# Kernel tuning notes

Hardware: AMD Instinct MI355X
Metric: run time of the kernel (lower is better)

The kernel has to match this reference:

```python
import jax, jax.numpy as jnp
from jax import lax
import numpy as np

D_MODEL = 1024
BATCH = 16
SEQ = 256
DEPTH = 2
DEC_BATCH = 8
DEC_SEQ = 1024
PAST_LEN = 256

GRID_W = 64
LRU_W = 1024
LRU_BLOCKS = 16
LRU_BW = LRU_W // LRU_BLOCKS
CONV_W = 4
LRU_C = 8.0
N_HEADS = 16
N_KV = 4
HEAD_DIM = 64
Q_W = N_HEADS * HEAD_DIM
KV_W = N_KV * HEAD_DIM
ROPE_BASE = 10000.0
Q_BLOCK = 128
POOL_WINDOWS = (2, 4, 8, 16)
POOL_W = 1024
POOL_G = POOL_W // 4
D_FF = 3 * D_MODEL
FFN_CONV_W = 3
N_BRANCH = 3
IN_SIZES = (LRU_W, LRU_W, Q_W, KV_W, KV_W, POOL_W, N_BRANCH * D_MODEL)
IN_COLS = 2 * LRU_W + Q_W + 2 * KV_W + POOL_W + N_BRANCH * D_MODEL
EPS = 1e-6


F32 = jnp.float32


def rmsnorm(x, g):
    xf = x.astype(F32)
    y = xf * lax.rsqrt(jnp.mean(xf * xf, axis=-1, keepdims=True) + EPS)
    return (y * g.astype(F32)).astype(x.dtype)


def modulation(cond, w, b):
    return jax.nn.silu(cond) @ w + b


def dwconv(x, w, b):
    width = w.shape[0]
    left = (width - 1) // 2
    S = x.shape[1]
    xp = jnp.pad(x, ((0, 0), (left, width - 1 - left), (0, 0)))
    out = b
    for k in range(width):
        out = out + xp[:, k:k + S] * w[k]
    return out


def _lin_combine(left, right):
    a_l, b_l = left
    a_r, b_r = right
    return a_l * a_r, a_r * b_l + b_r


def rglru(x, w_r, b_r, w_i, b_i, lam, h0, reverse):
    B, S, W = x.shape
    xb = x.reshape(B, S, LRU_BLOCKS, LRU_BW)
    r = jax.nn.sigmoid(jnp.einsum('bsnk,nkj->bsnj', xb, w_r).reshape(B, S, W) + b_r)
    i = jax.nn.sigmoid(jnp.einsum('bsnk,nkj->bsnj', xb, w_i).reshape(B, S, W) + b_i)
    log_a = (LRU_C * r.astype(F32)) * jax.nn.log_sigmoid(lam.astype(F32))
    a = jnp.exp(log_a)
    u = jnp.sqrt(-jnp.expm1(2.0 * log_a)) * (i * x).astype(F32)
    if h0 is not None:
        edge = S - 1 if reverse else 0
        u = u.at[:, edge].add(a[:, edge] * h0.astype(F32))
    _, h = lax.associative_scan(_lin_combine, (a, u), axis=1, reverse=reverse)
    final = h[:, 0] if reverse else h[:, -1]
    return h.astype(x.dtype), final.astype(x.dtype)


def rope2d(x):
    S = x.shape[1]
    rows = S // GRID_W
    row = np.repeat(np.arange(rows), GRID_W).astype(np.float32)
    col = np.tile(np.arange(GRID_W), rows).astype(np.float32)
    half = HEAD_DIM // 2
    quarter = half // 2
    inv = (ROPE_BASE ** (-np.arange(quarter, dtype=np.float32) / quarter)).astype(np.float32)

    def rot(xh, pos):
        ang = jnp.asarray(pos[:, None] * inv[None, :])
        cos = jnp.cos(ang)[None, :, None, :].astype(x.dtype)
        sin = jnp.sin(ang)[None, :, None, :].astype(x.dtype)
        x1, x2 = xh[..., :quarter], xh[..., quarter:]
        return jnp.concatenate([x1 * cos - x2 * sin, x1 * sin + x2 * cos], axis=-1)

    return jnp.concatenate([rot(x[..., :half], row), rot(x[..., half:], col)], axis=-1)


def attend(q, k, v):
    B, Sq = q.shape[0], q.shape[1]
    G = N_HEADS // N_KV
    nb = Sq // Q_BLOCK
    scale = HEAD_DIM ** -0.5
    qb = q.reshape(B, nb, Q_BLOCK, N_KV, G, HEAD_DIM).transpose(1, 0, 2, 3, 4, 5)
    kf = k.astype(F32)

    def block(qi):
        s = jnp.einsum('bqkgd,bskd->bkgqs', qi.astype(F32), kf) * scale
        p = jax.nn.softmax(s, axis=-1)
        return jnp.einsum('bkgqs,bskd->bqkgd', p.astype(v.dtype), v)

    o = lax.map(block, qb)
    return o.transpose(1, 0, 2, 3, 4, 5).reshape(B, Sq, Q_W)


def pool_mixer(u, w_pool, scale):
    B, S, C = u.shape
    uf = u.astype(F32)
    cs = jnp.pad(jnp.cumsum(uf, axis=1), ((0, 0), (1, 0), (0, 0)))
    t = np.arange(S)
    outs = []
    for g, w in enumerate(POOL_WINDOWS):
        lo = np.clip(t - w // 2, 0, S)
        hi = np.clip(t - w // 2 + w, 0, S)
        sl = slice(g * POOL_G, (g + 1) * POOL_G)
        csg = cs[..., sl]
        cnt = jnp.asarray((hi - lo).astype(np.float32))[None, :, None]
        mean = (csg[:, hi] - csg[:, lo]) / cnt
        d = (mean - uf[..., sl]).astype(u.dtype)
        outs.append(d @ w_pool[g])
    return jnp.concatenate(outs, axis=-1) * scale


def mixers(h, p, ctx):
    B, S, _ = h.shape
    splits = [int(s) for s in np.cumsum(IN_SIZES)[:-1]]
    xr, yr, q, k, v, up, gl = jnp.split(h @ p['w_in'], splits, axis=-1)
    xr = dwconv(xr, p['conv_w'], p['conv_b'])
    h0f = None if ctx is None else ctx[2][:, 0]
    h0b = None if ctx is None else ctx[2][:, 1]
    hf, sf = rglru(xr, p['w_rg'][0], p['b_rg'][0], p['w_ig'][0], p['b_ig'][0], p['lru_lambda'][0], h0f, False)
    hb, sb = rglru(xr, p['w_rg'][1], p['b_rg'][1], p['w_ig'][1], p['b_ig'][1], p['lru_lambda'][1], h0b, True)
    branch_a = ((hf + hb) * jax.nn.gelu(yr)) @ p['w_br_a']
    q = rmsnorm(q.reshape(B, S, N_HEADS, HEAD_DIM), p['q_norm_g'])
    k = rmsnorm(k.reshape(B, S, N_KV, HEAD_DIM), p['k_norm_g'])
    v = v.reshape(B, S, N_KV, HEAD_DIM)
    if ctx is None:
        o = attend(q, k, v)
    else:
        o = attend(rope2d(q), jnp.concatenate([ctx[0], rope2d(k)], axis=1), jnp.concatenate([ctx[1], v], axis=1))
    branch_b = o @ p['w_br_b']
    branch_c = pool_mixer(up, p['w_pool'], p['pool_scale']) @ p['w_br_c']
    ga, gb, gc = jnp.split(jax.nn.sigmoid(gl + p['b_gate']), N_BRANCH, axis=-1)
    out = (ga * branch_a + gb * branch_b + gc * branch_c) @ p['w_o']
    new_ctx = (k, v, jnp.stack([sf, sb], axis=1)) if ctx is None else None
    return out, new_ctx


def conv_ffn(h, p):
    z = dwconv(h @ p['w_up'], p['ffn_conv_w'], p['ffn_conv_b'])
    g, val = jnp.split(z, 2, axis=-1)
    return (jax.nn.silu(g) * val) @ p['w_down']


def trunk_block(x, mod, p, ctx):
    sh1, sc1, g1, sh2, sc2, g2 = jnp.split(mod, 6, axis=-1)
    h = rmsnorm(x, p['norm1_g']) * (1.0 + sc1) + sh1
    mix, new_ctx = mixers(h, p, ctx)
    x = x + g1 * mix
    h = rmsnorm(x, p['norm2_g']) * (1.0 + sc2) + sh2
    x = x + g2 * conv_ffn(h, p)
    return x, new_ctx


def setup_inputs(seed: int = 0) -> dict:
    key = jax.random.key(seed)
    ks = jax.random.split(key, 40)
    D = D_MODEL

    def nrm(k, shape, s):
        return jax.random.normal(k, shape, F32) * s

    lam_p = jax.random.uniform(ks[14], (DEPTH, 2, LRU_W), F32, minval=0.9, maxval=0.999)
    return {
        'x_prompt': nrm(ks[0], (BATCH, SEQ, D), 1.0),
        'x_sample': nrm(ks[1], (DEC_BATCH, DEC_SEQ, D), 1.0),
        'cache_k': nrm(ks[2], (DEC_BATCH, DEPTH, PAST_LEN, N_KV, HEAD_DIM), 1.0),
        'cache_v': nrm(ks[3], (DEC_BATCH, DEPTH, PAST_LEN, N_KV, HEAD_DIM), 1.0),
        'state_lru': nrm(ks[4], (DEC_BATCH, DEPTH, 2, LRU_W), 0.5),
        'c': nrm(ks[5], (DEC_BATCH, D), 1.0),
        'c_ctx': nrm(ks[6], (D,), 1.0),
        'norm1_g': 1.0 + nrm(ks[7], (DEPTH, D), 0.02),
        'norm2_g': 1.0 + nrm(ks[8], (DEPTH, D), 0.02),
        'w_mod': nrm(ks[9], (DEPTH, D, 6 * D), 0.5 * D ** -0.5),
        'b_mod': nrm(ks[10], (DEPTH, 6 * D), 0.01),
        'w_in': nrm(ks[11], (DEPTH, D, IN_COLS), D ** -0.5),
        'b_gate': nrm(ks[12], (DEPTH, N_BRANCH * D), 0.01),
        'conv_w': nrm(ks[13], (DEPTH, CONV_W, LRU_W), CONV_W ** -0.5),
        'conv_b': nrm(ks[15], (DEPTH, LRU_W), 0.01),
        'w_rg': nrm(ks[16], (DEPTH, 2, LRU_BLOCKS, LRU_BW, LRU_BW), LRU_BW ** -0.5),
        'b_rg': nrm(ks[17], (DEPTH, 2, LRU_W), 0.01),
        'w_ig': nrm(ks[18], (DEPTH, 2, LRU_BLOCKS, LRU_BW, LRU_BW), LRU_BW ** -0.5),
        'b_ig': nrm(ks[19], (DEPTH, 2, LRU_W), 0.01),
        'lru_lambda': jnp.log(lam_p) - jnp.log1p(-lam_p),
        'q_norm_g': 1.0 + nrm(ks[20], (DEPTH, HEAD_DIM), 0.02),
        'k_norm_g': 1.0 + nrm(ks[21], (DEPTH, HEAD_DIM), 0.02),
        'w_pool': nrm(ks[22], (DEPTH, 4, POOL_G, POOL_G), POOL_G ** -0.5),
        'pool_scale': 1.0 + nrm(ks[23], (DEPTH, POOL_W), 0.02),
        'w_br_a': nrm(ks[24], (DEPTH, LRU_W, D), LRU_W ** -0.5),
        'w_br_b': nrm(ks[25], (DEPTH, Q_W, D), Q_W ** -0.5),
        'w_br_c': nrm(ks[26], (DEPTH, POOL_W, D), POOL_W ** -0.5),
        'w_o': nrm(ks[27], (DEPTH, D, D), D ** -0.5),
        'w_up': nrm(ks[28], (DEPTH, D, 2 * D_FF), D ** -0.5),
        'ffn_conv_w': nrm(ks[29], (DEPTH, FFN_CONV_W, 2 * D_FF), FFN_CONV_W ** -0.5),
        'ffn_conv_b': nrm(ks[30], (DEPTH, 2 * D_FF), 0.01),
        'w_down': nrm(ks[31], (DEPTH, D_FF, D), D_FF ** -0.5),
        'final_norm_g': 1.0 + nrm(ks[32], (D,), 0.02),
    }


def reference(x_prompt, x_sample, cache_k, cache_v, state_lru, c, c_ctx,
              norm1_g, norm2_g, w_mod, b_mod, w_in, b_gate, conv_w, conv_b,
              w_rg, b_rg, w_ig, b_ig, lru_lambda, q_norm_g, k_norm_g,
              w_pool, pool_scale, w_br_a, w_br_b, w_br_c, w_o,
              w_up, ffn_conv_w, ffn_conv_b, w_down, final_norm_g):
    xp = x_prompt
    xs = x_sample
    new_k, new_v, new_s = [], [], []
    for l in range(DEPTH):
        p = dict(norm1_g=norm1_g[l], norm2_g=norm2_g[l], w_in=w_in[l], b_gate=b_gate[l],
                 conv_w=conv_w[l], conv_b=conv_b[l], w_rg=w_rg[l], b_rg=b_rg[l],
                 w_ig=w_ig[l], b_ig=b_ig[l], lru_lambda=lru_lambda[l],
                 q_norm_g=q_norm_g[l], k_norm_g=k_norm_g[l], w_pool=w_pool[l],
                 pool_scale=pool_scale[l], w_br_a=w_br_a[l], w_br_b=w_br_b[l],
                 w_br_c=w_br_c[l], w_o=w_o[l], w_up=w_up[l], ffn_conv_w=ffn_conv_w[l],
                 ffn_conv_b=ffn_conv_b[l], w_down=w_down[l])
        mod_ctx = modulation(c_ctx, w_mod[l], b_mod[l])[None, None, :]
        mod_lat = modulation(c, w_mod[l], b_mod[l])[:, None, :]
        xp, (kc, vc, sc) = trunk_block(xp, mod_ctx, p, None)
        new_k.append(kc)
        new_v.append(vc)
        new_s.append(sc)
        xs, _ = trunk_block(xs, mod_lat, p, (cache_k[:, l], cache_v[:, l], state_lru[:, l]))
    y_prompt = rmsnorm(xp, final_norm_g)
    y_sample = rmsnorm(xs, final_norm_g)
    new_cache_k = jnp.stack(new_k, axis=1)
    new_cache_v = jnp.stack(new_v, axis=1)
    new_state_lru = jnp.stack(new_s, axis=1)
    return (y_prompt, y_sample, new_cache_k, new_cache_v, new_state_lru)
```

## Files before the change

kernel.hip:

```cpp
#include <hip/hip_runtime.h>
#include <hip/hip_cooperative_groups.h>
#include <cstdio>
namespace cg = cooperative_groups;

#define LAS __attribute__((address_space(3)))
#define DI __device__ __forceinline__
typedef unsigned short bf16_t;
typedef short bf16x8 __attribute__((ext_vector_type(8)));
typedef float f32x4 __attribute__((ext_vector_type(4)));
typedef float f32x16 __attribute__((ext_vector_type(16)));
typedef unsigned u32x4 __attribute__((ext_vector_type(4)));
typedef unsigned u32x2 __attribute__((ext_vector_type(2)));
typedef float f32x2_t __attribute__((ext_vector_type(2)));
typedef __bf16 bfx2 __attribute__((ext_vector_type(2)));

constexpr int MT = 12288, MCTX = 4096, DM = 1024;
constexpr size_t SLOT_E = (size_t)MT * 1024;
constexpr size_t SLOT_B = SLOT_E * 2;
constexpr size_t OFF_SLOTS = 0;
constexpr size_t OFF_KRAW = 8 * SLOT_B;
constexpr size_t OFF_VRAW = OFF_KRAW + (size_t)MT * 256 * 2;
constexpr size_t OFF_CK = OFF_VRAW + (size_t)MT * 256 * 2;
constexpr size_t OFF_VT = OFF_CK + (size_t)8 * 256 * 256 * 2;
constexpr size_t VT_LAT_E = (size_t)16 * 4 * 64 * 256;
// ... 360 lines not shown
    __syncthreads();
    if (threadIdx.x == 0) {
        unsigned* bar = (unsigned*)(p.ws() + OFF_BAR); const unsigned x = xb_xcc_id();
        volatile LAS unsigned* st = (volatile LAS unsigned*)(LAS unsigned char*)(shm + 131072);
        __builtin_amdgcn_s_waitcnt(0);
        unsigned nloc = st[0], nx = st[1];
        if (nloc == 0u) { xcd_barrier_complete(bar, x, nloc, nx); st[0] = nloc; st[1] = nx; }
        const unsigned old = xb_add(&bar[XB_XSUB(x)], 1u);
        const unsigned gen = old / nloc;
        if (old + 1u == (gen + 1u) * nloc) {
            __builtin_amdgcn_fence(__ATOMIC_RELEASE, "agent");
            asm volatile("s_waitcnt vmcnt(0)" ::: "memory");
            const unsigned og = xb_add(&bar[XB_TOP], 1u);
            const unsigned tg = og / nx;
            if (og + 1u == (tg + 1u) * nx) xb_add(&bar[XB_TOPGEN], 1u);
            else XB_SPIN(xb_ld(&bar[XB_TOPGEN]) == tg, bar);
            __builtin_amdgcn_fence(__ATOMIC_ACQUIRE, "agent");
            xb_add(&bar[XB_XGEN(x)], 1u);
            asm volatile("s_waitcnt vmcnt(0)" ::: "memory");
        } else {
            XB_SPIN(xb_ld(&bar[XB_XGEN(x)]) == gen, bar);
            __builtin_amdgcn_fence(__ATOMIC_ACQUIRE, "agent");
            asm volatile("s_waitcnt vmcnt(0)" ::: "memory");
        }
    }
    __syncthreads();
}

struct EpiResidNorm {
    static constexpr bool PERM = false, MERGE = false, AFTER_DRAIN = true;
    float* x; const float* modl; int gate_off; int mode; const float* gam; const float* modn; int sh_off, sc_off; bf16_t* dst; float* rss; unsigned* cnt; unsigned* bar; float* rsl;
    DI void fused(AccT& acc, const Unit& u, int wr, int wc, int fr, int fq) const {
        const int row0 = u.pm * 256 + wr * 64 + fr, col0 = u.pn * 256 + wc * 32 + 4 * fq;
        const int mrow = mod_row(u.pm * 256);
        const float* gp = modl + (size_t)mrow * 6144 + gate_off + col0;
        { f32x4 gv[2][2];
#pragma unroll
          for (int bj = 0; bj < 2; ++bj)
#pragma unroll
              for (int n = 0; n < 2; ++n) gv[bj][n] = *(const f32x4*)(gp + bj * 128 + n * 16);
          const float* xp = x + (size_t)row0 * 1024 + col0;
#pragma unroll
          for (int ai = 0; ai < 2; ++ai)
#pragma unroll
              for (int m = 0; m < 4; ++m) {
                  asm volatile("" : "+v"(xp));
                  float sq = 0.f;
#pragma unroll
                  for (int bj = 0; bj < 2; ++bj)
#pragma unroll
                      for (int n = 0; n < 2; ++n) { f32x4 xv = *(const f32x4*)(xp + bj * 128 + n * 16); xv += gv[bj][n] * acc[ai][bj][m][n]; acc[ai][bj][m][n] = xv; sq += xv[0] * xv[0] + xv[1] * xv[1] + xv[2] * xv[2] + xv[3] * xv[3]; }
                  sq += __shfl_xor(sq, 16); sq += __shfl_xor(sq, 32);
                  if (fq == 0) __hip_atomic_store(&rss[(size_t)(row0 + ai * 128 + m * 16) * 16 + u.pn * 4 + wc], sq, __ATOMIC_RELAXED, __HIP_MEMORY_SCOPE_AGENT);
                  xp += (m == 3 ? (128 - 48) : 16) * 1024;
              } }
        asm volatile("s_waitcnt vmcnt(0)" ::: "memory");
        __syncthreads();
        if (threadIdx.x == 0) { (void)xb_add(&cnt[u.pm], 1u); XB_SPIN(xb_ld(&cnt[u.pm]) < 4u, bar); }
        __syncthreads();
        float rs[2][4];
        { const int L = fq * 16 + fr; float* rw = rsl + (wr * 4 + wc) * 128;
#pragma unroll
          for (int ai = 0; ai < 2; ++ai) { const float* rp = rss + (size_t)(u.pm * 256 + ai * 128 + wr * 64 + L) * 16;
              float t = 0.f;
#pragma unroll
              for (int q = 0; q < 8; ++q) { const unsigned long long w = __hip_atomic_load((const unsigned long long*)rp + q, __ATOMIC_RELAXED, __HIP_MEMORY_SCOPE_AGENT); t += __uint_as_float((unsigned)w) + __uint_as_float((unsigned)(w >> 32)); }
              rw[ai * 64 + L] = rsqrtf(t * (1.0f / 1024.0f) + 1e-6f); }
#pragma unroll
          for (int ai = 0; ai < 2; ++ai)
#pragma unroll
              for (int m = 0; m < 4; ++m) rs[ai][m] = rw[ai * 64 + 16 * m + fr]; }
        { const float* mn = modn + (size_t)mrow * 6144 + col0;
          f32x4 ms[2][2], sh[2][2];
#pragma unroll
          for (int bj = 0; bj < 2; ++bj)
#pragma unroll
              for (int n = 0; n < 2; ++n) { const int cc = bj * 128 + n * 16; ms[bj][n] = *(const f32x4*)(gam + col0 + cc); sh[bj][n] = (f32x4){0.f, 0.f, 0.f, 0.f};
                  if (mode == 0) { ms[bj][n] = ms[bj][n] * (*(const f32x4*)(mn + sc_off + cc) + 1.0f); sh[bj][n] = *(const f32x4*)(mn + sh_off + cc); } }
          float* xq = x + (size_t)row0 * 1024 + col0; bf16_t* dq = dst + (size_t)row0 * 1024 + col0;
#pragma unroll
          for (int ai = 0; ai < 2; ++ai)
#pragma unroll
              for (int m = 0; m < 4; ++m) {
                  asm volatile("" : "+v"(xq), "+v"(dq));
#pragma unroll
                  for (int bj = 0; bj < 2; ++bj)
#pragma unroll
                      for (int n = 0; n < 2; ++n) { const int cc = bj * 128 + n * 16; const f32x4 y = acc[ai][bj][m][n] * rs[ai][m] * ms[bj][n] + sh[bj][n];
                          if (mode == 0) { *(f32x4*)(xq + cc) = acc[ai][bj][m][n]; u32x2 ob; ob[0] = pk2(y[0], y[1]); ob[1] = pk2(y[2], y[3]); *(u32x2*)(dq + cc) = ob; } else *(f32x4*)(xq + cc) = y; }
                  xq += (m == 3 ? (128 - 48) : 16) * 1024; dq += (m == 3 ? (128 - 48) : 16) * 1024;
              } }
    }
};

DI float wave_sum(float v) {
#pragma unroll
    for (int o = 32; o > 0; o >>= 1) v += __shfl_xor(v, o);
    return v;
}

DI void phase_mod(const KP p, unsigned char* shm) {
    float* sc = (float*)shm; float* red = sc + 9 * 1024;
    const int tid = ltid(); bool inited = false;
    const float* cond = p.in(5); const float* cctx = p.in(6);
    for (int it = lbid(); it < 192; it += lgdim()) {
        if (!inited) { for (int e = tid; e < 9 * 1024; e += 512) { const int r = e >> 10, k = e & 1023; const float v = r == 0 ? cctx[k] : cond[(r - 1) * 1024 + k]; sc[e] = v / (1.0f + expf(-v)); } __syncthreads(); inited = true; }
        const int l = it / 96, j0 = (it % 96) * 64, j = tid & 63, kq = tid >> 6;
        const float* w = p.in(9) + (size_t)l * 1024 * 6144 + j0 + j;
        float a0 = 0, a1 = 0, a2 = 0, a3 = 0, a4 = 0, a5 = 0, a6 = 0, a7 = 0, a8 = 0;
        for (int k = kq * 128; k < kq * 128 + 128; ++k) { const float wv = w[(size_t)k * 6144];
            a0 += sc[k] * wv; a1 += sc[1024 + k] * wv; a2 += sc[2048 + k] * wv; a3 += sc[3072 + k] * wv; a4 += sc[4096 + k] * wv; a5 += sc[5120 + k] * wv; a6 += sc[6144 + k] * wv; a7 += sc[7168 + k] * wv; a8 += sc[8192 + k] * wv; }
        float* rp = red + (kq * 9) * 64 + j;
        rp[0] = a0; rp[64] = a1; rp[128] = a2; rp[192] = a3; rp[256] = a4; rp[320] = a5; rp[384] = a6; rp[448] = a7; rp[512] = a8;
        __syncthreads();
        for (int e = tid; e < 576; e += 512) { const int r = e >> 6, jj = e & 63; float s = p.in(10)[(size_t)l * 6144 + j0 + jj];
            for (int q = 0; q < 8; ++q) s += red[(q * 9 + r) * 64 + jj];
            ((float*)(p.ws() + OFF_MOD))[((size_t)l * 9 + r) * 6144 + j0 + jj] = s; }
        __syncthreads();
    }
    __syncthreads();
}

DI void phase_kbound(const KP p, unsigned char* shm) {
    const int tid = ltid(), lane = tid & 63, wid = tid >> 6; float* red = (float*)shm; float* out = (float*)(p.ws() + OFF_KMAX);
    for (int it = lbid(); it < 64; it += lgdim()) {
        const int l = it >> 5, b = (it >> 2) & 7, hk = it & 3; const int key = tid >> 1, half = tid & 1;
        const float* src = p.in(2) + ((((size_t)b * 2 + l) * 256 + key) * 256) + hk * 64 + half * 32;
        float ss = 0.f;
#pragma unroll
        for (int i = 0; i < 8; ++i) { const f32x4 v = *(const f32x4*)(src + i * 4); ss += v[0] * v[0] + v[1] * v[1] + v[2] * v[2] + v[3] * v[3]; }
        ss += __shfl_xor(ss, 1);
#pragma unroll
        for (int o = 2; o < 64; o <<= 1) ss = fmaxf(ss, __shfl_xor(ss, o));
        if (lane == 0) red[wid] = ss;
        __syncthreads();
        if (tid == 0) { float m = red[0]; for (int w = 1; w < 8; ++w) m = fmaxf(m, red[w]); out[it] = m; }
        __syncthreads();
    }
    if (lbid() == lgdim() - 1 && tid < 2) { float g2 = 0.f; for (int d = 0; d < 64; ++d) { const float g = p.in(21)[tid * 64 + d]; g2 = fmaxf(g2, g * g); } out[64 + tid] = 64.0f * g2; }
}

DI void transpose_tile(const float* src, int N, int k0, int scol0, bf16_t* dst, int ldd, int drow0, float* tile) {
    const int tid = ltid();
#pragma unroll
    for (int i = 0; i < 2; ++i) { const int idx = tid + i * 512, k = idx >> 4, n4 = idx & 15; const f32x4 v = *(const f32x4*)(src + (size_t)(k0 + k) * N + scol0 + n4 * 4);
        float* t = tile + k * 65 + n4 * 4; t[0] = v[0]; t[1] = v[1]; t[2] = v[2]; t[3] = v[3]; }
    __syncthreads();
    { const int n = tid >> 3, kg = tid & 7; float f[8];
#pragma unroll
      for (int j = 0; j < 8; ++j) f[j] = tile[(kg * 8 + j) * 65 + n];
      *(u32x4*)(dst + (size_t)(drow0 + n) * ldd + k0 + kg * 8) = pack8(f); }
    __syncthreads();
}
DI void phase_weights(const KP p, int l, unsigned char* shm) {
    float* tile = (float*)shm; unsigned char* W = p.ws() + OFF_W;
    const int G = lgdim(), c = lbid(); int base = 0;
    auto run = [&](const float* src, int K, int N, bf16_t* dst, int ldd, int mode) {
        const int ntn = N / 64, ntk = K / 64, nt = ntn * ntk;
        int first = (c - base) % G; if (first < 0) first += G;
        for (int ti = first; ti < nt; ti += G) { const int kt = ti / ntn, nn = ti - kt * ntn; const int drow0 = nn * 64; int scol0 = drow0;
            if (mode == 1) { const int j = drow0 >> 8, w = drow0 & 255; scol0 = w < 128 ? 128 * j + w : 3072 + 128 * j + (w - 128); }
            transpose_tile(src, N, kt * 64, scol0, dst, ldd, drow0, tile); }
        base += nt;
    };
    run(p.in(11) + (size_t)l * 1024 * 7680, 1024, 7680, (bf16_t*)(W + W_IN), 1024, 0);
    run(p.in(28) + (size_t)l * 1024 * 6144, 1024, 6144, (bf16_t*)(W + W_UP), 1024, 1);
    run(p.in(31) + (size_t)l * 3072 * 1024, 3072, 1024, (bf16_t*)(W + W_DOWN), 3072, 0);
    run(p.in(24) + (size_t)l * 1024 * 1024, 1024, 1024, (bf16_t*)(W + W_BR), 1024, 0);
    run(p.in(25) + (size_t)l * 1024 * 1024, 1024, 1024, (bf16_t*)(W + W_BR) + (size_t)1024 * 1024, 1024, 0);
    run(p.in(26) + (size_t)l * 1024 * 1024, 1024, 1024, (bf16_t*)(W + W_BR) + (size_t)2 * 1024 * 1024, 1024, 0);
    run(p.in(27) + (size_t)l * 1024 * 1024, 1024, 1024, (bf16_t*)(W + W_O), 1024, 0);
    for (int g = 0; g < 4; ++g) run(p.in(22) + ((size_t)l * 4 + g) * 256 * 256, 256, 256, (bf16_t*)(W + W_POOL) + (size_t)g * 256 * 256, 256, 0);
    bf16_t* wg = (bf16_t*)(W + W_GATE);
    for (int e = lbid() * 512 + ltid(); e < 16 * 2 * 128 * 64; e += lgdim() * 512) {
        const int k = e & 63, col = (e >> 6) & 127, dir = (e >> 13) & 1, n = e >> 14;
        const float* src = (col < 64 ? p.in(15) : p.in(17)) + ((((size_t)l * 2 + dir) * 16 + n) * 64 + k) * 64 + (col & 63);
        wg[e] = (bf16_t)(pk2(*src, 0.f) & 0xffffu);
    }
}

DI void phase_norm(const KP p, int l, bool from_input, const float* gam, int sh_off, int sc_off, bf16_t* dst, bool final_) {
    const int tid_ = ltid(); const int lane = tid_ & 63, wid = tid_ >> 6;
    const float* modl = (const float*)(p.ws() + OFF_MOD) + (size_t)l * 9 * 6144;
    const int stride = lgdim() * 8;
    f32x4 gv[4];
#pragma unroll
    for (int i = 0; i < 4; ++i) gv[i] = *(const f32x4*)(gam + i * 256 + lane * 4);
    for (int mb = lbid() * 8 + wid; mb < MT; mb += 3 * stride) {
        f32x4 xv[3][4]; float ss[3];
#pragma unroll
        for (int r = 0; r < 3; ++r) { const int m = mb + r * stride; ss[r] = 0.f;
            if (m < MT) { const float* xr = from_input ? (m < MCTX ? p.in(0) + (size_t)m * 1024 : p.in(1) + (size_t)(m - MCTX) * 1024) : p.out() + (size_t)m * 1024;
#pragma unroll
                for (int i = 0; i < 4; ++i) xv[r][i] = *(const f32x4*)(xr + i * 256 + lane * 4); }
            else {
#pragma unroll
                for (int i = 0; i < 4; ++i) xv[r][i] = (f32x4){0.f, 0.f, 0.f, 0.f}; } }
#pragma unroll
        for (int r = 0; r < 3; ++r) {
#pragma unroll
            for (int i = 0; i < 4; ++i) ss[r] += xv[r][i][0] * xv[r][i][0] + xv[r][i][1] * xv[r][i][1] + xv[r][i][2] * xv[r][i][2] + xv[r][i][3] * xv[r][i][3];
            ss[r] = wave_sum(ss[r]); }
#pragma unroll
        for (int r = 0; r < 3; ++r) { const int m = mb + r * stride; if (m >= MT) continue;
            const float rs = rsqrtf(ss[r] * (1.0f / 1024.0f) + 1e-6f);
            const float* mr = modl + (size_t)mod_row(m) * 6144;
#pragma unroll
            for (int i = 0; i < 4; ++i) { const int cc = i * 256 + lane * 4;
                if (final_) { f32x4 y = xv[r][i] * rs * gv[i]; *(f32x4*)(p.out() + (size_t)m * 1024 + cc) = y; }
                else { const f32x4 scv = *(const f32x4*)(mr + sc_off + cc), shv = *(const f32x4*)(mr + sh_off + cc);
                    f32x4 y = xv[r][i] * rs * gv[i] * (scv + 1.0f) + shv; u32x2 o; o[0] = pk2(y[0], y[1]); o[1] = pk2(y[2], y[3]);
                    *(u32x2*)(dst + (size_t)m * 1024 + cc) = o;
                    if (from_input) *(f32x4*)(p.out() + (size_t)m * 1024 + cc) = xv[r][i]; }
            }
        }
    }
}

DI void phase_e1_elem(const KP p, int l, unsigned char* shm, int parts = 15) {
    float* tab = (float*)shm;
    const int tid = ltid();
    for (int e = tid; e < 1024; e += 512) { const int pos = e >> 4, j = e & 15; const float inv = exp2f(-(float)j * (13.287712379549449f / 16.0f)); const float ang = (float)pos * inv; tab[2 * e] = __cosf(ang); tab[2 * e + 1] = __sinf(ang); }
    __syncthreads();
    bf16_t* slots = (bf16_t*)(p.ws() + OFF_SLOTS);
    bf16_t* qb = slots + 3 * SLOT_E; bf16_t* kraw = (bf16_t*)(p.ws() + OFF_KRAW); bf16_t* vraw = (bf16_t*)(p.ws() + OFF_VRAW);
    const size_t gtid = (size_t)lbid() * 512 + tid, gsz = (size_t)lgdim() * 512;
    if (parts & 1) {
        auto qk_ptr = [&](size_t e) -> bf16_t* { const int i = (int)(e & 7); const int hh = 16 + (int)((e >> 3) & 3); const int m = (int)(e >> 5);
            return kraw + (size_t)m * 256 + (hh - 16) * 64 + i * 8; };
        auto qk_proc = [&](size_t e, u32x4 rawv, bf16_t* ptr) {
            const int i = (int)(e & 7); const int hh = 16 + (int)((e >> 3) & 3); const int m = (int)(e >> 5); const bool isq = false;
            float x[8]; unpack8(rawv, x);
            float ss = 0.f;
#pragma unroll
            for (int j = 0; j < 8; ++j) ss += x[j] * x[j];
            ss += __shfl_xor(ss, 1); ss += __shfl_xor(ss, 2); ss += __shfl_xor(ss, 4);
            const float rs = rsqrtf(ss * (1.0f / 64.0f) + 1e-6f);
            const float* g = (isq ? p.in(20) : p.in(21)) + l * 64 + i * 8; const f32x4 g0 = *(const f32x4*)g, g1 = *(const f32x4*)(g + 4);
#pragma unroll
            for (int j = 0; j < 4; ++j) { x[j] = x[j] * rs * g0[j]; x[4 + j] = x[4 + j] * rs * g1[j]; }
            const bool lat = m >= MCTX;
            float part[8];
#pragma unroll
            for (int j = 0; j < 8; ++j) part[j] = __shfl_xor(x[j], 2);
            if (lat) { const int t = (m - MCTX) & 1023; const int pos = (i < 4) ? (t >> 6) : (t & 63);
#pragma unroll
                for (int j = 0; j < 8; ++j) { const int jj = (i & 1) * 8 + j; const float cs = tab[2 * (pos * 16 + jj)], sn = tab[2 * (pos * 16 + jj) + 1];
                    x[j] = (i & 2) ? (part[j] * sn + x[j] * cs) : (x[j] * cs - part[j] * sn); }
            } else if (!isq) { float* o = p.out() + OUT_CK + ((((size_t)(m >> 8) * 2 + l) * 256 + (m & 255)) * 256) + (hh - 16) * 64 + i * 8;
                *(f32x4*)o = (f32x4){x[0], x[1], x[2], x[3]}; *(f32x4*)(o + 4) = (f32x4){x[4], x[5], x[6], x[7]}; }
            *(u32x4*)ptr = pack8(x); };
        const size_t N = (size_t)MT * 4 * 8;
        for (size_t e = gtid; e < N; e += 2 * gsz) { const size_t e1 = e + gsz; const bool has1 = e1 < N;
            bf16_t* p0 = qk_ptr(e); bf16_t* p1 = qk_ptr(has1 ? e1 : e);
            const u32x4 r0 = *(const u32x4*)p0, r1 = *(const u32x4*)p1;
            qk_proc(e, r0, p0); if (has1) qk_proc(e1, r1, p1); }
    }
    bf16_t* vT = (bf16_t*)(p.ws() + OFF_VT);
    if (parts & 2)
    for (size_t e = gtid; e < (size_t)MT * 32; e += gsz) {
        int seq, t, grp;
        if (e < (size_t)MCTX * 32) { t = (int)(e & 255); grp = (int)((e >> 8) & 31); seq = (int)(e >> 13); }
        else { const size_t e2 = e - (size_t)MCTX * 32; t = (int)(e2 & 1023); grp = (int)((e2 >> 10) & 31); seq = 16 + (int)(e2 >> 15); }
        const int hk = grp >> 3, dg = grp & 7; const int m = seq < 16 ? seq * 256 + t : MCTX + (seq - 16) * 1024 + t;
        const u32x4 raw = *(const u32x4*)(vraw + (size_t)m * 256 + hk * 64 + dg * 8);
        bf16_t* dstp; int Sk;
        if (seq < 16) { Sk = 256; dstp = vT + ((size_t)(seq * 4 + hk) * 64 + dg * 8) * 256 + t; }
        else { Sk = 1280; dstp = vT + VT_LAT_E + ((size_t)((seq - 16) * 4 + hk) * 64 + dg * 8) * 1280 + 256 + t; }
#pragma unroll
        for (int j = 0; j < 8; ++j) dstp[(size_t)j * Sk] = (bf16_t)((j & 1) ? (raw[j >> 1] >> 16) : (raw[j >> 1] & 0xffffu));
        if (seq < 16) { float f[8]; unpack8(raw, f); float* o = p.out() + OUT_CV + ((((size_t)seq * 2 + l) * 256 + t) * 256) + hk * 64 + dg * 8;
            *(f32x4*)o = (f32x4){f[0], f[1], f[2], f[3]}; *(f32x4*)(o + 4) = (f32x4){f[4], f[5], f[6], f[7]}; }
    }
    bf16_t* ck = (bf16_t*)(p.ws() + OFF_CK);
    if (parts & 4)
    for (size_t e = gtid; e < (size_t)8 * 256 * 32; e += gsz) {
        const int c8 = (int)(e & 31), t = (int)((e >> 5) & 255), b = (int)(e >> 13);
        const float* src = p.in(2) + ((((size_t)b * 2 + l) * 256 + t) * 256) + c8 * 8;
        float f[8]; const f32x4 a = *(const f32x4*)src, bb = *(const f32x4*)(src + 4); f[0] = a[0]; f[1] = a[1]; f[2] = a[2]; f[3] = a[3]; f[4] = bb[0]; f[5] = bb[1]; f[6] = bb[2]; f[7] = bb[3];
        *(u32x4*)(ck + ((size_t)b * 256 + t) * 256 + c8 * 8) = pack8(f);
    }
    if (parts & 4)
    for (size_t e = gtid; e < (size_t)8 * 32 * 256; e += gsz) {
        const int t = (int)(e & 255), grp = (int)((e >> 8) & 31), b = (int)(e >> 13); const int hk = grp >> 3, dg = grp & 7;
        const float* src = p.in(3) + ((((size_t)b * 2 + l) * 256 + t) * 256) + hk * 64 + dg * 8;
        bf16_t* dstp = vT + VT_LAT_E + ((size_t)(b * 4 + hk) * 64 + dg * 8) * 1280 + t;
#pragma unroll
        for (int j = 0; j < 8; ++j) dstp[(size_t)j * 1280] = (bf16_t)(pk2(src[j], 0.f) & 0xffffu);
    }
    const bf16_t* up = slots + 4 * SLOT_E; bf16_t* dd = slots;
    if (parts & 8) {
#define POOL_GROUP(GI, WW) \
        for (size_t e = gtid; e < (size_t)MT * 32; e += gsz) { \
            const int c8 = (GI) * 32 + (int)(e & 31), m = (int)(e >> 5); const int s0 = seq_start(m), S = seq_len(m), t = m - s0; \
            u32x4 rv[WW]; \
            _Pragma("unroll") for (int k = 0; k < (WW); ++k) { int tt = t - (WW) / 2 + k; tt = tt < 0 ? 0 : (tt >= S ? S - 1 : tt); rv[k] = *(const u32x4*)(up + (size_t)(s0 + tt) * 1024 + c8 * 8); } \
            float sum[8] = {0, 0, 0, 0, 0, 0, 0, 0}, self[8]; int cnt = 0; \
            _Pragma("unroll") for (int k = 0; k < (WW); ++k) { const int tt = t - (WW) / 2 + k; const bool ok = tt >= 0 && tt < S; cnt += ok ? 1 : 0; float f[8]; unpack8(rv[k], f); \
                _Pragma("unroll") for (int j = 0; j < 8; ++j) sum[j] += ok ? f[j] : 0.f; } \
            unpack8(rv[(WW) / 2], self); \
            const float inv = 1.0f / (float)cnt; \
            _Pragma("unroll") for (int j = 0; j < 8; ++j) sum[j] = sum[j] * inv - self[j]; \
            *(u32x4*)(dd + (size_t)m * 1024 + c8 * 8) = pack8(sum); }
        POOL_GROUP(0, 2) POOL_GROUP(1, 4) POOL_GROUP(2, 8) POOL_GROUP(3, 16)
#undef POOL_GROUP
    }
}

DI void phase_e2(const KP p, int l, const bf16_t* z, int ntl, int j0, bf16_t* act) {
    const float* cw = p.in(29) + (size_t)l * 3 * 6144; const float* cb = p.in(30) + (size_t)l * 6144;
    const int ldz = ntl * 256;
    const int gtid = lbid() * 512 + ltid(), gsz = lgdim() * 512;
    const int per_m = ntl * 16, rpt = gsz / per_m;
    const int r = gtid % per_m, mrow0 = gtid / per_m; const int jl = r >> 4, cg8 = r & 15;
    if (mrow0 >= rpt) return;
    f32x4 wv[2][4][2];
#pragma unroll
    for (int h = 0; h < 2; ++h) { const int wcol = h * 3072 + (j0 + jl) * 128 + cg8 * 8;
#pragma unroll
        for (int q = 0; q < 2; ++q) { wv[h][0][q] = *(const f32x4*)(cb + wcol + q * 4); wv[h][1][q] = *(const f32x4*)(cw + wcol + q * 4); wv[h][2][q] = *(const f32x4*)(cw + 6144 + wcol + q * 4); wv[h][3][q] = *(const f32x4*)(cw + 2 * 6144 + wcol + q * 4); } }
    const u32x4 zero = (u32x4){0, 0, 0, 0};
    for (int mb = mrow0; mb < MT; mb += 2 * rpt) {
        u32x4 zr[2][2][3];
#pragma unroll
        for (int u = 0; u < 2; ++u) { const int m = mb + u * rpt; const bool ok = m < MT; const int mm = ok ? m : mb;
            const int s0 = seq_start(mm), S = seq_len(mm), t = mm - s0; const bool hp = t > 0, hn = t < S - 1;
#pragma unroll
            for (int h = 0; h < 2; ++h) { const bf16_t* zp = z + (size_t)mm * ldz + jl * 256 + h * 128 + cg8 * 8;
                zr[u][h][0] = hp ? *(const u32x4*)(zp - ldz) : zero; zr[u][h][1] = *(const u32x4*)zp; zr[u][h][2] = hn ? *(const u32x4*)(zp + ldz) : zero; } }
#pragma unroll
        for (int u = 0; u < 2; ++u) { const int m = mb + u * rpt; if (m >= MT) continue;
// ... 82 lines not shown
        if (kg == (DIR == 0 ? 3 : 0)) {
#pragma unroll
            for (int cq = 0; cq < 4; ++cq) { float* sp = segs + ((par * 8 + wid) * 64 + cq * 16 + l16) * 2; sp[0] = Pl[cq]; sp[1] = Hl[cq]; } }
        __syncthreads();
        float cwl = cst[par * 64 + lane];
        { float sP[8], sH[8];
#pragma unroll
          for (int w2 = 0; w2 < 8; ++w2) { const f32x2_t v = *(const f32x2_t*)(segs + ((par * 8 + w2) * 64 + lane) * 2); sP[w2] = v[0]; sH[w2] = v[1]; }
#pragma unroll
          for (int jj = 0; jj < 8; ++jj) { const int w2 = DIR == 0 ? jj : 7 - jj; const bool before = DIR == 0 ? w2 < wid : w2 > wid; if (before) cwl = fmaf(sP[w2], cwl, sH[w2]); } }
#pragma unroll
        for (int cq = 0; cq < 4; ++cq) { const int c = cq * 16 + l16; const float cwv = __shfl(cwl, c);
            const float cl = fmaf(Pe[cq], cwv, He[cq]);
#pragma unroll
            for (int i = 0; i < 4; ++i) hh[cq][i] = fmaf(pp[cq][i], cl, hh[cq][i]);
            if (wid == (DIR == 0 ? 7 : 0) && kg == (DIR == 0 ? 3 : 0)) cst[(par ^ 1) * 64 + c] = hh[cq][DIR == 0 ? 3 : 0];
#pragma unroll
            for (int i = 0; i < 4; ++i) xw[(kg * 4 + i) * 68 + c] = hh[cq][i];
        }
#pragma unroll
        for (int i = 0; i < 2; ++i) { const int pc = lane + i * 64, tk = pc >> 3, part = pc & 7; const f32x4 h0 = *(const f32x4*)(xw + tk * 68 + part * 8), h1 = *(const f32x4*)(xw + tk * 68 + part * 8 + 4);
            float y[8], t[8], o[8]; unpack8(yv4[i], y); unpack8(tv4[i], t);
#pragma unroll
            for (int e = 0; e < 4; ++e) { o[e] = fmaf(h0[e], y[e], t[e]); o[4 + e] = fmaf(h1[e], y[4 + e], t[4 + e]); }
            if (wet) *(u32x4*)(yo + (size_t)(m0 + base + wid * 16 + tk) * 1024 + part * 8) = pack8(o); }
    }
    __syncthreads();
    if (wet && seq < 16 && tid < 64) p.out()[OUT_ST + (((size_t)seq * 2 + l) * 2 + DIR) * 1024 + n * 64 + tid] = cst[(nst & 1) * 64 + tid];
    __syncthreads();
}
DI void lru_item(const KP p, int l, int seq, int n, unsigned char* shm, bool wet = true) {
    __syncthreads();
    lru_sweep<0>(p, l, seq, n, shm, wet);
    lru_sweep<1>(p, l, seq, n, shm, wet);
}

DI void attn_item(const KP p, int l, int seq, int hk, int qb, unsigned char* shm, bool wet = true) {
    const int tid = ltid(), lane = tid & 63, wid = tid >> 6, h = lane >> 5, l32 = lane & 31;
    const bool lat = seq >= 16; const int m0 = lat ? MCTX + (seq - 16) * 1024 : seq * 256; const int Sk = lat ? 1280 : 256, nt = Sk >> 6;
    bf16_t* slots = (bf16_t*)(p.ws() + OFF_SLOTS); bf16_t* qbuf = slots + 3 * SLOT_E;
    const bf16_t* kraw = (const bf16_t*)(p.ws() + OFF_KRAW); const bf16_t* ck = (const bf16_t*)(p.ws() + OFF_CK);
    const bf16_t* vT = (const bf16_t*)(p.ws() + OFF_VT) + (lat ? VT_LAT_E + (size_t)((seq - 16) * 4 + hk) * 64 * 1280 : (size_t)(seq * 4 + hk) * 64 * 256);
    bf16_t* Kt = (bf16_t*)shm; bf16_t* Vt = (bf16_t*)(shm + 4 * 9216);
    const int head = hk * 4 + (wid >> 1); const int mq = m0 + qb * 64 + (wid & 1) * 32 + l32;
    bf16x8 Qf[4];
    { float qv[4][8]; float ss = 0.f;
#pragma unroll
      for (int ks = 0; ks < 4; ++ks) { unpack8(*(const u32x4*)(qbuf + (size_t)mq * 1024 + head * 64 + ks * 16 + h * 8), qv[ks]);
#pragma unroll
          for (int j = 0; j < 8; ++j) ss += qv[ks][j] * qv[ks][j]; }
      ss += __shfl_xor(ss, 32);
      const float rs = rsqrtf(ss * (1.0f / 64.0f) + 1e-6f);
      const float* gq = p.in(20) + l * 64 + h * 8;
#pragma unroll
      for (int ks = 0; ks < 4; ++ks) { const f32x4 g0 = *(const f32x4*)(gq + ks * 16), g1 = *(const f32x4*)(gq + ks * 16 + 4);
#pragma unroll
          for (int j = 0; j < 4; ++j) { qv[ks][j] *= rs * g0[j]; qv[ks][4 + j] *= rs * g1[j]; } }
      if (lat) { const int t = mq - m0;
#pragma unroll
          for (int j = 0; j < 8; ++j) { const float inv = exp2f(-(float)(h * 8 + j) * (13.287712379549449f / 16.0f));
              const float ar = (float)(t >> 6) * inv, ac = (float)(t & 63) * inv; const float cr = __cosf(ar), sr = __sinf(ar), cc = __cosf(ac), sc = __sinf(ac);
              const float a1 = qv[0][j], a2 = qv[1][j], b1 = qv[2][j], b2 = qv[3][j];
              qv[0][j] = a1 * cr - a2 * sr; qv[1][j] = a1 * sr + a2 * cr; qv[2][j] = b1 * cc - b2 * sc; qv[3][j] = b1 * sc + b2 * cc; } }
#pragma unroll
      for (int ks = 0; ks < 4; ++ks) Qf[ks] = __builtin_bit_cast(bf16x8, pack8(qv[ks])); }
    float offs;
    { float qq = 0.f;
#pragma unroll
      for (int ks = 0; ks < 4; ++ks)
#pragma unroll
          for (int j = 0; j < 8; ++j) { const float v = __uint_as_float(((unsigned)(unsigned short)Qf[ks][j]) << 16); qq += v * v; }
      qq += __shfl_xor(qq, 32);
      const float* kb = (const float*)(p.ws() + OFF_KMAX); float kmx = kb[64 + l]; if (lat) kmx = fmaxf(kmx, kb[(l * 8 + (seq - 16)) * 4 + hk]);
      offs = 1.01f * 0.125f * 1.4426950408889634f * sqrtf(qq * kmx); }
    const int lr = tid >> 3, lp = tid & 7;
    auto kaddr = [&](int kt) -> const bf16_t* { if (lat) { return kt < 4 ? ck + ((size_t)(seq - 16) * 256 + kt * 64 + lr) * 256 + hk * 64 + lp * 8 : kraw + (size_t)(m0 + (kt - 4) * 64 + lr) * 256 + hk * 64 + lp * 8; }
                                                  return kraw + (size_t)(m0 + kt * 64 + lr) * 256 + hk * 64 + lp * 8; };
    u32x4 kA = *(const u32x4*)kaddr(0), vA = *(const u32x4*)(vT + (size_t)lr * Sk + lp * 8);
    u32x4 kB = *(const u32x4*)kaddr(1), vB = *(const u32x4*)(vT + (size_t)lr * Sk + 64 + lp * 8);
    f32x16 O0, O1;
#pragma unroll
    for (int r = 0; r < 16; ++r) { O0[r] = 0.f; O1[r] = 0.f; }
    float lrun = 0.f; const float cs = 0.125f * 1.4426950408889634f;
    auto compute = [&](const bf16_t* Kb, const bf16_t* Vb) {
        f32x16 st0, st1;
#pragma unroll
        for (int r = 0; r < 16; ++r) { st0[r] = 0.f; st1[r] = 0.f; }
        bf16x8 ka[4][2];
#pragma unroll
        for (int ks = 0; ks < 4; ++ks) { ka[ks][0] = *(const bf16x8*)(Kb + (l32) * 72 + ks * 16 + h * 8); ka[ks][1] = *(const bf16x8*)(Kb + (32 + l32) * 72 + ks * 16 + h * 8); }
        __builtin_amdgcn_s_setprio(1);
#pragma unroll
        for (int ks = 0; ks < 4; ++ks) { st0 = __builtin_amdgcn_mfma_f32_32x32x16_bf16(ka[ks][0], Qf[ks], st0, 0, 0, 0); st1 = __builtin_amdgcn_mfma_f32_32x32x16_bf16(ka[ks][1], Qf[ks], st1, 0, 0, 0); }
        __builtin_amdgcn_s_setprio(0);
        float psum = 0.f;
#pragma unroll
        for (int r = 0; r < 16; ++r) { const float p0 = __builtin_amdgcn_exp2f(fmaf(st0[r], cs, -offs)), p1 = __builtin_amdgcn_exp2f(fmaf(st1[r], cs, -offs)); st0[r] = p0; st1[r] = p1; psum += p0 + p1; }
        lrun += psum;
#pragma unroll
        for (int kb = 0; kb < 2; ++kb)
#pragma unroll
            for (int s = 0; s < 2; ++s) {
                u32x4 pb;
                if (kb == 0) { pb[0] = pk2(st0[8 * s + 0], st0[8 * s + 1]); pb[1] = pk2(st0[8 * s + 2], st0[8 * s + 3]); pb[2] = pk2(st0[8 * s + 4], st0[8 * s + 5]); pb[3] = pk2(st0[8 * s + 6], st0[8 * s + 7]); }
                else { pb[0] = pk2(st1[8 * s + 0], st1[8 * s + 1]); pb[1] = pk2(st1[8 * s + 2], st1[8 * s + 3]); pb[2] = pk2(st1[8 * s + 4], st1[8 * s + 5]); pb[3] = pk2(st1[8 * s + 6], st1[8 * s + 7]); }
                const bf16x8 Pb = __builtin_bit_cast(bf16x8, pb);
                { const bf16_t* vp = Vb + (l32) * 68 + kb * 32 + 16 * s + 4 * h; const u32x2 v0 = *(const u32x2*)vp, v1 = *(const u32x2*)(vp + 8); u32x4 va; va[0] = v0[0]; va[1] = v0[1]; va[2] = v1[0]; va[3] = v1[1];
                  O0 = __builtin_amdgcn_mfma_f32_32x32x16_bf16(__builtin_bit_cast(bf16x8, va), Pb, O0, 0, 0, 0); }
                { const bf16_t* vp = Vb + (32 + l32) * 68 + kb * 32 + 16 * s + 4 * h; const u32x2 v0 = *(const u32x2*)vp, v1 = *(const u32x2*)(vp + 8); u32x4 va; va[0] = v0[0]; va[1] = v0[1]; va[2] = v1[0]; va[3] = v1[1];
                  O1 = __builtin_amdgcn_mfma_f32_32x32x16_bf16(__builtin_bit_cast(bf16x8, va), Pb, O1, 0, 0, 0); }
            }
    };
#pragma unroll 1
    for (int it = 0; it < (nt >> 1); ++it) {
        const int sb = (it & 1) * 2; bf16_t* K0 = Kt + sb * 4608; bf16_t* K1 = K0 + 4608; bf16_t* V0 = Vt + sb * 4352; bf16_t* V1 = V0 + 4352;
        *(u32x4*)(K0 + lr * 72 + lp * 8) = kA; *(u32x4*)(K1 + lr * 72 + lp * 8) = kB;
        { u32x2 w0, w1; w0[0] = vA[0]; w0[1] = vA[1]; w1[0] = vA[2]; w1[1] = vA[3]; *(u32x2*)(V0 + lr * 68 + lp * 8) = w0; *(u32x2*)(V0 + lr * 68 + lp * 8 + 4) = w1; }
        { u32x2 w0, w1; w0[0] = vB[0]; w0[1] = vB[1]; w1[0] = vB[2]; w1[1] = vB[3]; *(u32x2*)(V1 + lr * 68 + lp * 8) = w0; *(u32x2*)(V1 + lr * 68 + lp * 8 + 4) = w1; }
        __syncthreads();
        const int kt = it * 2;
        if (kt + 2 < nt) { kA = *(const u32x4*)kaddr(kt + 2); vA = *(const u32x4*)(vT + (size_t)lr * Sk + (kt + 2) * 64 + lp * 8);
                           kB = *(const u32x4*)kaddr(kt + 3); vB = *(const u32x4*)(vT + (size_t)lr * Sk + (kt + 3) * 64 + lp * 8); }
        compute(K0, V0);
        compute(K1, V1);
    }
    const float ltot = lrun + __shfl_xor(lrun, 32); const float inv = 1.0f / ltot;
    if (wet)
#pragma unroll
    for (int rg = 0; rg < 4; ++rg) { const int d = 8 * rg + 4 * h; u32x2 o;
        o[0] = pk2(O0[4 * rg] * inv, O0[4 * rg + 1] * inv); o[1] = pk2(O0[4 * rg + 2] * inv, O0[4 * rg + 3] * inv); *(u32x2*)(qbuf + (size_t)mq * 1024 + head * 64 + d) = o;
        o[0] = pk2(O1[4 * rg] * inv, O1[4 * rg + 1] * inv); o[1] = pk2(O1[4 * rg + 2] * inv, O1[4 * rg + 3] * inv); *(u32x2*)(qbuf + (size_t)mq * 1024 + head * 64 + 32 + d) = o; }
    __syncthreads();
}

__global__ void __launch_bounds__(512) mega(Params p_unused) {
    KP p = fresh_kp();
    extern __shared__ __attribute__((aligned(16))) unsigned char shm[];
    cg::grid_group grid = cg::this_grid();
    LAS unsigned char* lds = (LAS unsigned char*)shm;
    bf16_t* slots = (bf16_t*)(p.ws() + OFF_SLOTS); unsigned char* W = p.ws() + OFF_W;
    const int G = lgdim(), c = lbid();
    if (lbid() < 0) grid.sync();
    gbar_post(p, shm);
    phase_mod(p, shm);
    phase_kbound(p, shm);
    phase_weights(p, 0, shm);
#if EXP == 5
    phase_mod(p, shm); phase_weights(p, 0, shm);
#endif
    gbar(p, shm); p = fresh_kp();
#pragma unroll 1
    for (int l = 0; l < 2; ++l) {
        const float* modl = (const float*)(p.ws() + OFF_MOD) + (size_t)l * 9 * 6144;
        if (l == 0) phase_norm(p, 0, true, p.in(7), 0, 1024, slots, false);
        else phase_weights(p, 1, shm);
#if EXP == 1
        for (int r = 0; r < 12; ++r) gbar(p, shm);
#endif
        gbar(p, shm); p = fresh_kp();
        { pg8::Gemm g{slots, (const bf16_t*)(W + W_IN), 1024, 1024, 1024, 48, 30, 1, 0, 0, 0, 0, 0};
          EpiInProj E{slots, (bf16_t*)(p.ws() + OFF_KRAW), (bf16_t*)(p.ws() + OFF_VRAW), p.in(12) + (size_t)l * 3072};
          pg8::gemm_phase(lds, g, E);
#if EXP == 4
          __syncthreads(); pg8::gemm_phase(lds, g, E);
#endif
        }
        gbar(p, shm); p = fresh_kp();
        phase_e1_elem(p, l, shm);
#if EXP == 8
        __syncthreads(); phase_e1_elem(p, l, shm, 14);
#endif
        gbar(p, shm); p = fresh_kp();
        { pg8::Gemm g{slots, (const bf16_t*)(W + W_POOL), 1024, 256, 256, 48, 4, 1, 0, 256, 0, 0, 0};
          EpiScaleBf16 E{slots, 1024, 0, p.in(23) + (size_t)l * 1024};
          if (G != 256) pg8::gemm_phase(lds, g, E); else if (c >= 128) pg8::gemm_phase(lds, g, E, 128, c - 128); }
        __syncthreads();
#if EXP == 3
        { const bool dry = lbid() < 0;
          if (c < 128) lru_item(p, l, 16 + (c >> 4), c & 15, shm, dry); else { for (int k = 0; k < 2; ++k) { const int it = (c - 128) * 2 + k; lru_item(p, l, it >> 4, it & 15, shm, dry); } } }
#endif
        if (G == 256) { if (c < 128) lru_item(p, l, 16 + (c >> 4), c & 15, shm); else { for (int k = 0; k < 2; ++k) { const int it = (c - 128) * 2 + k; lru_item(p, l, it >> 4, it & 15, shm); } } }
        else for (int it = c; it < 384; it += G) { if (it < 128) lru_item(p, l, 16 + (it >> 4), it & 15, shm); else lru_item(p, l, (it - 128) >> 4, (it - 128) & 15, shm); }
        if (G == 256) {
            for (int it = c; it < 512; it += 256) attn_item(p, l, 16 + (it >> 6), (it >> 4) & 3, it & 15, shm);
            if (c >= 128) for (int k = 0; k < 2; ++k) { const int j = (c - 128) * 2 + k; attn_item(p, l, j >> 4, (j >> 2) & 3, j & 3, shm); }
        } else
        for (int it = c; it < 768; it += G) { if (it < 512) attn_item(p, l, 16 + (it >> 6), (it >> 4) & 3, it & 15, shm); else { const int j = it - 512; attn_item(p, l, j >> 4, (j >> 2) & 3, j & 3, shm); } }
        gbar(p, shm); p = fresh_kp();
        { pg8::Gemm g{slots + 4 * SLOT_E, (const bf16_t*)(W + W_BR), 1024, 1024, 1024, 48, 4, 1, 0, 0, -(long)SLOT_E, -4 * (long)SLOT_E, (long)1024 * 1024};
          EpiMerge E{slots + 5 * SLOT_E, false};
#if EXP == 9
          { EpiMerge E2{slots + 5 * SLOT_E, lbid() >= 0}; pg8::gemm_phase(lds, g, E2); __syncthreads(); }
#endif
          pg8::gemm_phase(lds, g, E); }
        gbar(p, shm); p = fresh_kp();
        { pg8::Gemm g{slots + 7 * SLOT_E, (const bf16_t*)(W + W_O), 1024, 1024, 1024, 48, 4, 1, 0, 0, 0, 0, 0};
          EpiResidNorm E{p.out(), modl, 2048, 0, p.in(8) + l * 1024, modl, 3072, 4096, slots, (float*)(p.ws() + OFF_RSS), (unsigned*)(p.ws() + OFF_CNT) + (l * 2 + 0) * 48, (unsigned*)(p.ws() + OFF_BAR), (float*)(shm + 131072 + 16)};
          pg8::gemm_phase(lds, g, E); }
        gbar(p, shm); p = fresh_kp();
        { pg8::Gemm g{slots, (const bf16_t*)(W + W_UP), 1024, 1024, 1024, 48, 24, 1, 0, 0, 0, 0, 0};
          float* zedge = (float*)(slots + 1 * SLOT_E); float* zpart = zedge + (size_t)192 * 2 * 6144;
          EpiUpFused E{slots + 5 * SLOT_E, zedge, zpart, p.in(29) + (size_t)l * 3 * 6144, p.in(30) + (size_t)l * 6144};
          pg8::gemm_phase(lds, g, E); }
        gbar(p, shm); p = fresh_kp();
        { pg8::Gemm g{slots + 5 * SLOT_E, (const bf16_t*)(W + W_DOWN), 3072, 3072, 3072, 48, 4, 1, 0, 0, 0, 0, 0};
          { Unit u0; if (pg8::next_unit(g, 0, G, c, u0)) { const float* zedge = (const float*)(slots + 1 * SLOT_E);
              ffn_fixup(u0.pm, slots + 5 * SLOT_E, zedge, zedge + (size_t)192 * 2 * 6144, p.in(29) + (size_t)l * 3 * 6144, p.in(30) + (size_t)l * 6144); } }
          const float* modn = (const float*)(p.ws() + OFF_MOD) + (size_t)9 * 6144;
          EpiResidNorm E{p.out(), modl, 5120, l == 0 ? 0 : 1, l == 0 ? p.in(7) + 1024 : p.in(32), modn, 0, 1024, slots, (float*)(p.ws() + OFF_RSS), (unsigned*)(p.ws() + OFF_CNT) + (l * 2 + 1) * 48, (unsigned*)(p.ws() + OFF_BAR), (float*)(shm + 131072 + 16)};
          pg8::gemm_phase(lds, g, E); }
        gbar(p, shm); p = fresh_kp();
    }
}

extern "C" void kernel_launch(void* const* d_in, const int* in_sizes, int n_in, void* d_out, int out_size, void* d_ws, size_t ws_size, hipStream_t stream) {
    static int grid_blocks = 0;
    if (!grid_blocks) {
        int dev = 0, cus = 0, per_cu = 0;
        (void)hipGetDevice(&dev);
        (void)hipDeviceGetAttribute(&cus, hipDeviceAttributeMultiprocessorCount, dev);
        if (hipFuncSetAttribute((const void*)mega, hipFuncAttributeMaxDynamicSharedMemorySize, LDS_BYTES) != hipSuccess) { fprintf(stderr, "setattr failed\n"); return; }
        if (hipOccupancyMaxActiveBlocksPerMultiprocessor(&per_cu, (const void*)mega, 512, LDS_BYTES) != hipSuccess || per_cu < 1) { fprintf(stderr, "occupancy query failed\n"); return; }
        grid_blocks = cus;
    }
    if (ws_size < WS_NEED || n_in < 33) { fprintf(stderr, "workspace too small: %zu < %zu\n", ws_size, (size_t)WS_NEED); return; }
    Params p{};
    for (int i = 0; i < 33; ++i) p.in[i] = (const float*)d_in[i];
    p.out = (float*)d_out; p.ws = (unsigned char*)d_ws;
    (void)hipMemsetAsync((unsigned char*)d_ws + OFF_BAR, 0, (size_t)XCD_BAR_WORDS * 4 + 256 * 4 + 256 * 4, stream);
    void* args[] = {&p};
    hipError_t e = hipLaunchCooperativeKernel((void*)mega, dim3(grid_blocks), dim3(512), args, LDS_BYTES, stream);
    if (e != hipSuccess) fprintf(stderr, "cooperative launch failed: %s (grid %d)\n", hipGetErrorString(e), grid_blocks);
}
```

Measured before the change: 1.844 ms.

## Overlap layer-1 weight conversion with layer-0 phases and drop its barrier

The layer-1 weight transpose to bf16 no longer runs as its own phase before layer 1 with a grid barrier. It is split by weight group into idle slots of earlier phases. W_IN, branch, out-proj, pool and gate weights are converted by blocks 128 and up after the layer-0 up-projection. W_UP is converted by blocks 192 and up after the layer-0 down-projection. W_DOWN is converted in layer 1 after the element-wise phase. This removes one grid-wide sync and hides the conversion behind compute, but it relies on those blocks having slack and on write-after-read ordering of the shared weight buffers. The down-phase path for 256 blocks also omits a __syncthreads before reusing shared memory.

New measurement: 1.836 ms. Within noise of the previous version (-0.4%).

```diff
diff --git a/kernel.hip b/kernel.hip
--- a/kernel.hip
+++ b/kernel.hip
@@ -536,9 +536,9 @@
       *(u32x4*)(dst + (size_t)(drow0 + n) * ldd + k0 + kg * 8) = pack8(f); }
     __syncthreads();
 }
-DI void phase_weights(const KP p, int l, unsigned char* shm) {
+DI void phase_weights(const KP p, int l, unsigned char* shm, int mask = 31, int Gw = 0, int cw = 0) {
     float* tile = (float*)shm; unsigned char* W = p.ws() + OFF_W;
-    const int G = lgdim(), c = lbid(); int base = 0;
+    const int G = Gw > 0 ? Gw : lgdim(), c = Gw > 0 ? cw : lbid(); int base = 0;
     auto run = [&](const float* src, int K, int N, bf16_t* dst, int ldd, int mode) {
         const int ntn = N / 64, ntk = K / 64, nt = ntn * ntk;
         int first = (c - base) % G; if (first < 0) first += G;
@@ -547,20 +547,22 @@
             transpose_tile(src, N, kt * 64, scol0, dst, ldd, drow0, tile); }
         base += nt;
     };
-    run(p.in(11) + (size_t)l * 1024 * 7680, 1024, 7680, (bf16_t*)(W + W_IN), 1024, 0);
-    run(p.in(28) + (size_t)l * 1024 * 6144, 1024, 6144, (bf16_t*)(W + W_UP), 1024, 1);
-    run(p.in(31) + (size_t)l * 3072 * 1024, 3072, 1024, (bf16_t*)(W + W_DOWN), 3072, 0);
+    if (mask & 1) run(p.in(11) + (size_t)l * 1024 * 7680, 1024, 7680, (bf16_t*)(W + W_IN), 1024, 0);
+    if (mask & 2) run(p.in(28) + (size_t)l * 1024 * 6144, 1024, 6144, (bf16_t*)(W + W_UP), 1024, 1);
+    if (mask & 4) run(p.in(31) + (size_t)l * 3072 * 1024, 3072, 1024, (bf16_t*)(W + W_DOWN), 3072, 0);
+    if (mask & 8) {
     run(p.in(24) + (size_t)l * 1024 * 1024, 1024, 1024, (bf16_t*)(W + W_BR), 1024, 0);
     run(p.in(25) + (size_t)l * 1024 * 1024, 1024, 1024, (bf16_t*)(W + W_BR) + (size_t)1024 * 1024, 1024, 0);
     run(p.in(26) + (size_t)l * 1024 * 1024, 1024, 1024, (bf16_t*)(W + W_BR) + (size_t)2 * 1024 * 1024, 1024, 0);
-    run(p.in(27) + (size_t)l * 1024 * 1024, 1024, 1024, (bf16_t*)(W + W_O), 1024, 0);
+    run(p.in(27) + (size_t)l * 1024 * 1024, 1024, 1024, (bf16_t*)(W + W_O), 1024, 0); }
+    if (mask & 16) {
     for (int g = 0; g < 4; ++g) run(p.in(22) + ((size_t)l * 4 + g) * 256 * 256, 256, 256, (bf16_t*)(W + W_POOL) + (size_t)g * 256 * 256, 256, 0);
     bf16_t* wg = (bf16_t*)(W + W_GATE);
-    for (int e = lbid() * 512 + ltid(); e < 16 * 2 * 128 * 64; e += lgdim() * 512) {
+    for (int e = c * 512 + ltid(); e < 16 * 2 * 128 * 64; e += G * 512) {
         const int k = e & 63, col = (e >> 6) & 127, dir = (e >> 13) & 1, n = e >> 14;
         const float* src = (col < 64 ? p.in(15) : p.in(17)) + ((((size_t)l * 2 + dir) * 16 + n) * 64 + k) * 64 + (col & 63);
         wg[e] = (bf16_t)(pk2(*src, 0.f) & 0xffffu);
-    }
+    } }
 }
 
 DI void phase_norm(const KP p, int l, bool from_input, const float* gam, int sh_off, int sc_off, bf16_t* dst, bool final_) {
@@ -949,12 +951,11 @@
 #pragma unroll 1
     for (int l = 0; l < 2; ++l) {
         const float* modl = (const float*)(p.ws() + OFF_MOD) + (size_t)l * 9 * 6144;
-        if (l == 0) phase_norm(p, 0, true, p.in(7), 0, 1024, slots, false);
-        else phase_weights(p, 1, shm);
+        if (l == 0) { phase_norm(p, 0, true, p.in(7), 0, 1024, slots, false);
 #if EXP == 1
         for (int r = 0; r < 12; ++r) gbar(p, shm);
 #endif
-        gbar(p, shm); p = fresh_kp();
+        gbar(p, shm); p = fresh_kp(); }
         { pg8::Gemm g{slots, (const bf16_t*)(W + W_IN), 1024, 1024, 1024, 48, 30, 1, 0, 0, 0, 0, 0};
           EpiInProj E{slots, (bf16_t*)(p.ws() + OFF_KRAW), (bf16_t*)(p.ws() + OFF_VRAW), p.in(12) + (size_t)l * 3072};
           pg8::gemm_phase(lds, g, E);
@@ -964,6 +965,7 @@
         }
         gbar(p, shm); p = fresh_kp();
         phase_e1_elem(p, l, shm);
+        if (l == 1) { __syncthreads(); phase_weights(p, 1, shm, 4); }
 #if EXP == 8
         __syncthreads(); phase_e1_elem(p, l, shm, 14);
 #endif
@@ -978,6 +980,11 @@
 #endif
         if (G == 256) { if (c < 128) lru_item(p, l, 16 + (c >> 4), c & 15, shm); else { for (int k = 0; k < 2; ++k) { const int it = (c - 128) * 2 + k; lru_item(p, l, it >> 4, it & 15, shm); } } }
         else for (int it = c; it < 384; it += G) { if (it < 128) lru_item(p, l, 16 + (it >> 4), it & 15, shm); else lru_item(p, l, (it - 128) >> 4, (it - 128) & 15, shm); }
+#if EXP == 2
+        { const bool dry = lbid() < 0;
+            for (int it = c; it < 512; it += 256) attn_item(p, l, 16 + (it >> 6), (it >> 4) & 3, it & 15, shm, dry);
+            if (c >= 128) for (int k = 0; k < 2; ++k) { const int j = (c - 128) * 2 + k; attn_item(p, l, j >> 4, (j >> 2) & 3, j & 3, shm, dry); } }
+#endif
         if (G == 256) {
             for (int it = c; it < 512; it += 256) attn_item(p, l, 16 + (it >> 6), (it >> 4) & 3, it & 15, shm);
             if (c >= 128) for (int k = 0; k < 2; ++k) { const int j = (c - 128) * 2 + k; attn_item(p, l, j >> 4, (j >> 2) & 3, j & 3, shm); }
@@ -998,14 +1005,18 @@
         { pg8::Gemm g{slots, (const bf16_t*)(W + W_UP), 1024, 1024, 1024, 48, 24, 1, 0, 0, 0, 0, 0};
           float* zedge = (float*)(slots + 1 * SLOT_E); float* zpart = zedge + (size_t)192 * 2 * 6144;
           EpiUpFused E{slots + 5 * SLOT_E, zedge, zpart, p.in(29) + (size_t)l * 3 * 6144, p.in(30) + (size_t)l * 6144};
-          pg8::gemm_phase(lds, g, E); }
+          pg8::gemm_phase(lds, g, E);
+          if (l == 0 && G == 256 && c >= 128) { __syncthreads(); phase_weights(p, 1, shm, 1 | 8 | 16, 128, c - 128); }
+          else if (l == 0 && G != 256) { __syncthreads(); phase_weights(p, 1, shm, 1 | 8 | 16); } }
         gbar(p, shm); p = fresh_kp();
         { pg8::Gemm g{slots + 5 * SLOT_E, (const bf16_t*)(W + W_DOWN), 3072, 3072, 3072, 48, 4, 1, 0, 0, 0, 0, 0};
           { Unit u0; if (pg8::next_unit(g, 0, G, c, u0)) { const float* zedge = (const float*)(slots + 1 * SLOT_E);
               ffn_fixup(u0.pm, slots + 5 * SLOT_E, zedge, zedge + (size_t)192 * 2 * 6144, p.in(29) + (size_t)l * 3 * 6144, p.in(30) + (size_t)l * 6144); } }
           const float* modn = (const float*)(p.ws() + OFF_MOD) + (size_t)9 * 6144;
           EpiResidNorm E{p.out(), modl, 5120, l == 0 ? 0 : 1, l == 0 ? p.in(7) + 1024 : p.in(32), modn, 0, 1024, slots, (float*)(p.ws() + OFF_RSS), (unsigned*)(p.ws() + OFF_CNT) + (l * 2 + 1) * 48, (unsigned*)(p.ws() + OFF_BAR), (float*)(shm + 131072 + 16)};
-          pg8::gemm_phase(lds, g, E); }
+          pg8::gemm_phase(lds, g, E);
+          if (l == 0 && G == 256 && c >= 192) phase_weights(p, 1, shm, 2, 64, c - 192);
+          else if (l == 0 && G != 256) { __syncthreads(); phase_weights(p, 1, shm, 2); } }
         gbar(p, shm); p = fresh_kp();
     }
 }
```
